# Performance work log

Hardware: AMD Instinct MI355X
Metric: run time of the kernel (lower is better)

The kernel has to match this reference:

```python
"""Two layers of a hybrid decoder trunk with parallel head groups (Hymba-style), run for one prompt group and one sample group that share the same weights.

Per layer: x <- x + W_out[ concat( A(h) * silu(zA), B(h) * silu(zB) ) ] with h = RMSNorm(x).
One combined input projection (D_MODEL -> 3*A_WIDTH + 4*B_WIDTH) has its columns partitioned into
  A: u, v, zA  (A_WIDTH each)  chunked causal spatial gating (gMLP SGU), 4 channel groups of 64
  B: q, k, v, zB (B_WIDTH each) dilated sliding-window attention, 12 heads of 64, QK-norm, ALiBi,
     every head uses the three (window, dilation) patterns (128,1), (512,4), (2048,16) over keys gathered
     by stride; the three outputs are merged per head and position with weights proportional to their
     softmax denominators.

Inputs:
  x_prompt (BATCH, SEQ, D_MODEL)            positions 0..SEQ-1
  x_sample (DEC_BATCH, DEC_SEQ, D_MODEL)    positions PAST_LEN..PAST_LEN+DEC_SEQ-1
  cache_k, cache_v (DEPTH, DEC_BATCH, min(WINDOW, PAST_LEN), B_HEADS, HEAD_DIM)  window buffer of the
      last rows (keys stored after QK-norm), row r <-> position PAST_LEN - L + r
  weights: norm_g (DEPTH, D_MODEL), w_in (DEPTH, D_MODEL, PROJ_WIDTH), sgu_g (DEPTH, A_WIDTH),
      w_spatial (DEPTH, A_GROUPS, CHUNK, CHUNK), b_spatial (DEPTH, A_GROUPS, CHUNK),
      q_norm_g (DEPTH, HEAD_DIM), k_norm_g (DEPTH, HEAD_DIM), w_out (DEPTH, MIX_WIDTH, D_MODEL)
Outputs (tuple):
  y_prompt        (BATCH, SEQ, D_MODEL)
  y_sample        (DEC_BATCH, DEC_SEQ, D_MODEL)
  new_k_prompt    (DEPTH, BATCH, min(WINDOW, SEQ), B_HEADS, HEAD_DIM)   last window rows of the prompt
  new_v_prompt    (DEPTH, BATCH, min(WINDOW, SEQ), B_HEADS, HEAD_DIM)
  new_k_sample    (DEPTH, DEC_BATCH, DEC_SEQ, B_HEADS, HEAD_DIM)        rows to append to the window buffer
  new_v_sample    (DEPTH, DEC_BATCH, DEC_SEQ, B_HEADS, HEAD_DIM)
  new_sgu_v_sample (DEPTH, DEC_BATCH, DEC_SEQ, A_WIDTH)                 normalised v rows of the new chunk
"""
import jax, jax.numpy as jnp
from jax import lax

D_MODEL = 1024
BATCH = 1
SEQ = 16384
DEPTH = 2
DEC_BATCH = 32
DEC_SEQ = 1
PAST_LEN = 16384

MIX_WIDTH = D_MODEL
HEAD_DIM = 64
A_WIDTH = MIX_WIDTH // 4
A_GROUPS = A_WIDTH // HEAD_DIM
B_WIDTH = MIX_WIDTH - A_WIDTH
B_HEADS = B_WIDTH // HEAD_DIM
CHUNK = 128
PATTERNS = ((128, 1), (512, 4), (2048, 16))
WINDOW = 2048
Q_BLOCK = 128
_SIZES = (A_WIDTH, A_WIDTH, A_WIDTH, B_WIDTH, B_WIDTH, B_WIDTH, B_WIDTH)
PROJ_WIDTH = sum(_SIZES)
SPLIT_AT = tuple(sum(_SIZES[:i + 1]) for i in range(len(_SIZES) - 1))
EPS = 1e-6


def rms_norm(x, g):
    xf = x.astype(jnp.float32)
    y = xf * lax.rsqrt(jnp.mean(xf * xf, axis=-1, keepdims=True) + EPS)
    return (y * g.astype(jnp.float32)).astype(x.dtype)


def alibi_slopes():
    return 2.0 ** (-8.0 * jnp.arange(1, B_HEADS + 1, dtype=jnp.float32) / B_HEADS)


def chunk_spatial_gate(u, v, sgu_g, w_s, b_s):
    """u, v: (B, T, A_WIDTH); chunks of CHUNK start at row 0 (positions 128-aligned).
    Returns u * (tril(W_s) vn + b) per channel group, and vn (B, T, A_WIDTH)."""
    bn, t, _ = v.shape
    n_chunks = -(-t // CHUNK)
    pad = n_chunks * CHUNK - t
    vn = rms_norm(v, sgu_g)
    vp = jnp.pad(vn, ((0, 0), (0, pad), (0, 0))).reshape(bn, n_chunks, CHUNK, A_GROUPS, HEAD_DIM)
    mask = jnp.tril(jnp.ones((CHUNK, CHUNK), dtype=bool))
    w = jnp.where(mask[None], w_s, jnp.zeros_like(w_s))
    mixed = jnp.einsum('gts,bcsgd->bctgd', w, vp) + b_s.T[None, None, :, :, None]
    mixed = mixed.reshape(bn, n_chunks * CHUNK, A_WIDTH)[:, :t]
    return u * mixed, vn


def dilated_attend(q, k, v, q_idx, slopes):
    """q: (B, Q, H, Dh) normed and scaled; k, v: (B, Tk, H, Dh); q_idx: (Q,) row of each query in k.
    Each pattern gathers keys at rows q_idx - j*dil, j = 0..window/dil, and the three pattern outputs
    are merged with weights proportional to their softmax denominators."""
    outs, lses = [], []
    for win, dil in PATTERNS:
        j = jnp.arange(win // dil + 1)
        idx = q_idx[:, None] - j[None, :] * dil
        valid = idx >= 0
        idxc = jnp.maximum(idx, 0)
        kg = k[:, idxc]
        vg = v[:, idxc]
        s = jnp.einsum('bqhd,bqjhd->bqhj', q, kg, preferred_element_type=jnp.float32)
        dist = (j * dil).astype(jnp.float32)
        s = s - slopes[:, None] * dist[None, :]
        s = jnp.where(valid[None, :, None, :], s, -jnp.inf)
        m = jnp.max(s, axis=-1, keepdims=True)
        p = jnp.exp(s - m)
        den = jnp.sum(p, axis=-1, keepdims=True)
        o = jnp.einsum('bqhj,bqjhd->bqhd', (p / den).astype(v.dtype), vg,
                       preferred_element_type=jnp.float32)
        outs.append(o)
        lses.append((m + jnp.log(den))[..., 0])
    wts = jax.nn.softmax(jnp.stack(lses, axis=0), axis=0)
    out = jnp.einsum('pbqh,pbqhd->bqhd', wts, jnp.stack(outs, axis=0))
    return out.astype(q.dtype)


def mixer_inputs(x, norm_g, w_in, q_g, k_g):
    bn, t, _ = x.shape
    h = rms_norm(x, norm_g)
    p = jnp.einsum('btd,de->bte', h, w_in)
    ua, va, za, q, k, v, zb = jnp.split(p, SPLIT_AT, axis=-1)
    q = rms_norm(q.reshape(bn, t, B_HEADS, HEAD_DIM), q_g) * (HEAD_DIM ** -0.5)
    k = rms_norm(k.reshape(bn, t, B_HEADS, HEAD_DIM), k_g)
    v = v.reshape(bn, t, B_HEADS, HEAD_DIM)
    return ua, va, za, q, k, v, zb


def mixer_output(x, a, za, o, zb, w_out):
    bn, t, _ = x.shape
    a = a * jax.nn.silu(za)
    b = o.reshape(bn, t, B_WIDTH) * jax.nn.silu(zb)
    return x + jnp.einsum('bte,ed->btd', jnp.concatenate([a, b], axis=-1), w_out)


def setup_inputs(seed: int = 0) -> dict:
    key = jax.random.key(seed)
    ks = jax.random.split(key, 12)
    cache_len = min(WINDOW, PAST_LEN)
    f32 = jnp.float32
    return {
        "x_prompt": jax.random.normal(ks[0], (BATCH, SEQ, D_MODEL), f32),
        "x_sample": jax.random.normal(ks[1], (DEC_BATCH, DEC_SEQ, D_MODEL), f32),
        "cache_k": jax.random.normal(ks[2], (DEPTH, DEC_BATCH, cache_len, B_HEADS, HEAD_DIM), f32),
        "cache_v": jax.random.normal(ks[3], (DEPTH, DEC_BATCH, cache_len, B_HEADS, HEAD_DIM), f32),
        "norm_g": 1.0 + 0.02 * jax.random.normal(ks[4], (DEPTH, D_MODEL), f32),
        "w_in": jax.random.normal(ks[5], (DEPTH, D_MODEL, PROJ_WIDTH), f32) * D_MODEL ** -0.5,
        "sgu_g": 1.0 + 0.02 * jax.random.normal(ks[6], (DEPTH, A_WIDTH), f32),
        "w_spatial": jax.random.normal(ks[7], (DEPTH, A_GROUPS, CHUNK, CHUNK), f32) * CHUNK ** -0.5,
        "b_spatial": 0.1 * jax.random.normal(ks[8], (DEPTH, A_GROUPS, CHUNK), f32),
        "q_norm_g": 1.0 + 0.02 * jax.random.normal(ks[9], (DEPTH, HEAD_DIM), f32),
        "k_norm_g": 1.0 + 0.02 * jax.random.normal(ks[10], (DEPTH, HEAD_DIM), f32),
        "w_out": jax.random.normal(ks[11], (DEPTH, MIX_WIDTH, D_MODEL), f32) * MIX_WIDTH ** -0.5,
    }


def reference(x_prompt, x_sample, cache_k, cache_v, norm_g, w_in, sgu_g, w_spatial, b_spatial,
              q_norm_g, k_norm_g, w_out):
    slopes = alibi_slopes()
    xp, xs = x_prompt, x_sample
    bp, tp, _ = xp.shape
    bs, ts, _ = xs.shape
    n_blocks = tp // Q_BLOCK
    keep_p = min(WINDOW, tp)
    cache_len = cache_k.shape[2]
    kp_new, vp_new, ks_new, vs_new, sgu_new = [], [], [], [], []
    for l in range(DEPTH):
        ua, va, za, q, k, v, zb = mixer_inputs(xp, norm_g[l], w_in[l], q_norm_g[l], k_norm_g[l])
        a_out, _ = chunk_spatial_gate(ua, va, sgu_g[l], w_spatial[l], b_spatial[l])
        qb = q.reshape(bp, n_blocks, Q_BLOCK, B_HEADS, HEAD_DIM).transpose(1, 0, 2, 3, 4)

        def attend_block(args, k=k, v=v):
            q_blk, i = args
            q_idx = i * Q_BLOCK + jnp.arange(Q_BLOCK)
            return dilated_attend(q_blk, k, v, q_idx, slopes)

        ob = lax.map(attend_block, (qb, jnp.arange(n_blocks)))
        o = ob.transpose(1, 0, 2, 3, 4).reshape(bp, tp, B_HEADS, HEAD_DIM)
        kp_new.append(k[:, tp - keep_p:])
        vp_new.append(v[:, tp - keep_p:])
        xp = mixer_output(xp, a_out, za, o, zb, w_out[l])

        ua, va, za, q, k, v, zb = mixer_inputs(xs, norm_g[l], w_in[l], q_norm_g[l], k_norm_g[l])
        a_out, vn = chunk_spatial_gate(ua, va, sgu_g[l], w_spatial[l], b_spatial[l])
        k_ext = jnp.concatenate([cache_k[l].astype(k.dtype), k], axis=1)
        v_ext = jnp.concatenate([cache_v[l].astype(v.dtype), v], axis=1)
        o = dilated_attend(q, k_ext, v_ext, cache_len + jnp.arange(ts), slopes)
        ks_new.append(k)
        vs_new.append(v)
        sgu_new.append(vn)
        xs = mixer_output(xs, a_out, za, o, zb, w_out[l])

    new_k_prompt = jnp.stack(kp_new, axis=0)
    new_v_prompt = jnp.stack(vp_new, axis=0)
    new_k_sample = jnp.stack(ks_new, axis=0)
    new_v_sample = jnp.stack(vs_new, axis=0)
    new_sgu_v_sample = jnp.stack(sgu_new, axis=0)
    return (xp, xs, new_k_prompt, new_v_prompt, new_k_sample, new_v_sample, new_sgu_v_sample)
```

## Files before the change

kernel.hip:

```cpp
#include <hip/hip_runtime.h>
#include <hip/hip_cooperative_groups.h>
#include <cstdio>
namespace cg = cooperative_groups;

#define LAS __attribute__((address_space(3)))
typedef unsigned short bf16_t;
typedef short bf16x8 __attribute__((ext_vector_type(8)));
typedef float f32x4 __attribute__((ext_vector_type(4)));
typedef float f32x16 __attribute__((ext_vector_type(16)));
typedef unsigned u32x2 __attribute__((ext_vector_type(2)));
typedef unsigned u32x4 __attribute__((ext_vector_type(4)));

constexpr int D_MODEL = 1024, SEQ = 16384, NS = 32, TTOK = SEQ + NS  , MPAD = 16640, PROJ = 3840, CACHE = 2048;
constexpr int NTHREADS = 512;
constexpr int LDS_BYTES = 150 * 1024;
constexpr int LDS_XB = 128 * 1024;
constexpr int LDS_CTL = 150 * 1024 - 16;
constexpr float LOG2E = 1.4426950408889634f;

constexpr size_t O_YP = 0, O_YS = 16777216, O_KP = O_YS + 32768, O_VP = O_KP + 3145728, O_KS = O_VP + 3145728, O_VS = O_KS + 49152, O_SG = O_VS + 49152;

struct Params {
    const float *x_prompt, *x_sample, *cache_k, *cache_v, *norm_g, *w_in, *sgu_g, *w_sp, *b_sp, *qg, *kg, *w_out;
    float* out;
    unsigned char* ws;
    int phase_lo, phase_hi;
};
constexpr size_t al4k(size_t b) { return (b + 4095) & ~(size_t)4095; }
constexpr size_t WS_WINT = 0;
constexpr size_t WS_WOUTT = WS_WINT + al4k((size_t)2 * PROJ * 1024 * 2);
constexpr size_t WS_HB = WS_WOUTT + al4k((size_t)2 * 1024 * 1024 * 2);
constexpr size_t WS_P = WS_HB + al4k((size_t)MPAD * 1024 * 2);
constexpr size_t WS_VT1 = WS_P + al4k((size_t)MPAD * PROJ * 2);
constexpr size_t WS_VT2 = WS_VT1 + al4k((size_t)768 * SEQ * 2);
constexpr size_t WS_VT3 = WS_VT2 + al4k((size_t)768 * SEQ * 2);
constexpr size_t WS_G = WS_VT3 + al4k((size_t)768 * SEQ * 2);
constexpr size_t WS_X1 = WS_G + al4k((size_t)MPAD * 1024 * 2);
constexpr size_t WS_KF = WS_X1 + al4k((size_t)TTOK * 1024 * 4);
constexpr size_t WS_CTL = WS_KF + 3 * al4k((size_t)768 * SEQ * 2);
constexpr size_t WS_END = WS_CTL + 4096;
#define WSP(p, T, OFF) ((T*)((p).ws + (OFF)))

__device__ __forceinline__ bf16_t f2bf(float f) { unsigned u = __float_as_uint(f); u += 0x7FFFu + ((u >> 16) & 1u); return (bf16_t)(u >> 16); }
__device__ __forceinline__ unsigned pk2(float lo, float hi) { return (unsigned)f2bf(lo) | ((unsigned)f2bf(hi) << 16); }
__device__ __forceinline__ float bf2f(bf16_t b) { return __uint_as_float(((unsigned)b) << 16); }
__device__ __forceinline__ float bflo(unsigned u) { return __uint_as_float(u << 16); }
__device__ __forceinline__ float bfhi(unsigned u) { return __uint_as_float(u & 0xFFFF0000u); }
__device__ __forceinline__ int opaque_tid() { int t = threadIdx.x; asm volatile("" : "+v"(t)); return t; }
__device__ __forceinline__ float silu(float x) { return x / (1.0f + __expf(-x)); }

namespace pg8 {
constexpr int BM = 256, BK = 64, HALF = 128, HTB = HALF * BK * 2, STAGE_BYTES = 8 * HTB, NXCD = 8, WGM = 8;
__device__ __forceinline__ int lds_byte(int r, int c) { const int st = (r >> 4) * 2 + (c >> 5), rr = r & 15, cc = c & 31, ob = rr * 64 + cc * 2; return st * 1024 + (ob ^ (((ob >> 9) & 1) << 5)); }
__device__ __forceinline__ void stage_rc(int b, int& R, int& C) { const int st = b / 1024, sb = b % 1024, swz = sb ^ (((sb >> 9) & 1) << 5); R = (st >> 1) * 16 + swz / 64; C = (st & 1) * 32 + (swz % 64) / 2; }
struct Unit { int pm, pn; };
struct Gemm { const bf16_t* A; const bf16_t* Bt; int K; };

struct Order {
    int nM, nN, nwg, G, c, i0, Loff, pm_add, pn_skip_from, pn_skip_by;
    __device__ bool next(int i, Unit& u) const {
        const long L = (long)(i + i0) * G + c - Loff; if (L < 0 || L >= nwg) return false;
        int wgid = (int)L; { const int q = nwg / NXCD, r = nwg % NXCD, xcd = wgid % NXCD, off = wgid / NXCD; wgid = (xcd < r ? xcd * (q + 1) : r * (q + 1) + (xcd - r) * q) + off; }
        const int nig = WGM * nN, gid = wgid / nig, fm = gid * WGM, gsz = (nM - fm) < WGM ? (nM - fm) : WGM;
        u.pm = fm + ((wgid % nig) % gsz) + pm_add; int pn = (wgid % nig) / gsz; if (pn >= pn_skip_from) pn += pn_skip_by; u.pn = pn; return true;
    }
};

template <class Epi>
__device__ __forceinline__ void gemm_phase(LAS unsigned char* lds, const Gemm g, const Order& S, const Epi& E) {
    const int tid = opaque_tid(), wid = __builtin_amdgcn_readfirstlane(tid >> 6), lane = tid & 63, wr = wid >> 2, wc = wid & 3, fr = lane & 15, fq = lane >> 4;
    const int K = g.K, nt = K / BK;
    unsigned voffA[2], voffB[2];
#pragma unroll
    for (int i = 0; i < 2; ++i) { int R, C; stage_rc(tid * 16 + i * 8192, R, C); const int Rb = Epi::BPERM ? (64 * (R >> 5) + 16 * ((R >> 2) & 3) + 4 * ((R >> 4) & 1) + (R & 3)) : R;
        voffA[i] = (unsigned)(R * K + C) * 2u; voffB[i] = (unsigned)(Rb * K + C) * 2u; }
    const size_t kstep = (size_t)(BK * 2);
    const size_t hstep = (size_t)HALF * K * 2;
    const size_t hstepB = Epi::BPERM ? (size_t)8 * K * 2 : hstep;
    const size_t tstep = 2 * hstep;
    const unsigned ldsw = (unsigned)wid * 1024u;
    const int aoff = lds_byte(wr * 64 + fr, fq * 8), boff = lds_byte(wc * 32 + fr, fq * 8);
#define PG8_SA(b, h) (((b) * 2 + (h)) * HTB)
#define PG8_SB(b, h) ((4 + (b) * 2 + (h)) * HTB)
#define PG8_STAGE(bufoff, gbase, voff) do { _Pragma("unroll") for (int _i = 0; _i < 2; ++_i) \
        __builtin_amdgcn_global_load_lds((const unsigned*)((const char*)(gbase) + (voff)[_i]), (LAS unsigned*)(lds + (bufoff) + ldsw + _i * 8192), 16, 0, 0); } while (0)
#define PG8_LDA(dst, b, h) do { _Pragma("unroll") for (int m = 0; m < 4; ++m) _Pragma("unroll") for (int k = 0; k < 2; ++k) dst[m][k] = *(const LAS bf16x8*)(lds + PG8_SA(b, h) + aoff + m * 2048 + k * 1024); } while (0)
#define PG8_LDB(dst, b, h) do { _Pragma("unroll") for (int n = 0; n < 2; ++n) _Pragma("unroll") for (int k = 0; k < 2; ++k) dst[n][k] = *(const LAS bf16x8*)(lds + PG8_SB(b, h) + boff + n * 2048 + k * 1024); } while (0)
#define PG8_MMA(ai, bj, At, Bt) do { __builtin_amdgcn_s_setprio(1); _Pragma("unroll") for (int m = 0; m < 4; ++m) _Pragma("unroll") for (int n = 0; n < 2; ++n) _Pragma("unroll") for (int k = 0; k < 2; ++k) \
        acc[ai][bj][m][n] = __builtin_amdgcn_mfma_f32_16x16x32_bf16(Bt[n][k], At[m][k], acc[ai][bj][m][n], 0, 0, 0); __builtin_amdgcn_s_setprio(0); } while (0)
#define PG8_WAIT_V(n) asm volatile("s_waitcnt vmcnt(" #n ")" ::: "memory")
#define PG8_WAIT_L(n) asm volatile("s_waitcnt lgkmcnt(" #n ")" ::: "memory")
#define PG8_BAR __builtin_amdgcn_s_barrier()
#define PG8_SCHED __builtin_amdgcn_sched_barrier(0)
    Unit cur, nxt; int ui = 0;
    if (!S.next(0, cur)) return;
    f32x4 acc[2][2][4][2];
#pragma unroll
    for (int a = 0; a < 2; ++a)
#pragma unroll
        for (int b = 0; b < 2; ++b)
#pragma unroll
            for (int m = 0; m < 4; ++m)
#pragma unroll
                for (int n = 0; n < 2; ++n) acc[a][b][m][n] = (f32x4){0.f, 0.f, 0.f, 0.f};
    bf16x8 At[4][2], B0[2][2], B1[2][2];
    const char* cA = (const char*)g.A + (size_t)cur.pm * tstep; const char* cB = (const char*)g.Bt + (size_t)cur.pn * tstep;
    PG8_STAGE(PG8_SB(0, 0), cB, voffB); PG8_STAGE(PG8_SA(0, 0), cA, voffA); PG8_STAGE(PG8_SB(0, 1), cB + hstepB, voffB); PG8_STAGE(PG8_SA(0, 1), cA + hstep, voffA);
    if (wr == 1) PG8_BAR;
    PG8_WAIT_V(4); PG8_BAR;
    PG8_STAGE(PG8_SB(1, 0), cB + kstep, voffB); PG8_STAGE(PG8_SA(1, 0), cA + kstep, voffA); PG8_STAGE(PG8_SB(1, 1), cB + hstepB + kstep, voffB);
    PG8_WAIT_V(6); PG8_BAR;
    for (;;) {
        const bool has_next = S.next(ui + 1, nxt);
        const char* nA = has_next ? (const char*)g.A + (size_t)nxt.pm * tstep : cA; const char* nB = has_next ? (const char*)g.Bt + (size_t)nxt.pn * tstep : cB;
        for (int t = 0; t < nt; t += 2) {
            const bool last = (t == nt - 2);
            const char* a1 = cA + (size_t)(t + 1) * kstep;
            const char* a2 = last ? nA : cA + (size_t)(t + 2) * kstep; const char* b2 = last ? nB : cB + (size_t)(t + 2) * kstep;
            const char* a3 = a2 + kstep; const char* b3 = b2 + kstep;
            PG8_LDB(B0, 0, 0); PG8_SCHED; PG8_LDA(At, 0, 0); PG8_STAGE(PG8_SA(1, 1), a1 + hstep, voffA);
            PG8_WAIT_L(8); PG8_BAR; PG8_WAIT_L(0); PG8_MMA(0, 0, At, B0); PG8_BAR; PG8_SCHED;
            PG8_LDB(B1, 0, 1); PG8_STAGE(PG8_SB(0, 0), b2, voffB);
            PG8_BAR; PG8_WAIT_L(0); PG8_MMA(0, 1, At, B1); PG8_BAR;
            PG8_LDA(At, 0, 1); PG8_STAGE(PG8_SA(0, 0), a2, voffA);
            PG8_BAR; PG8_WAIT_L(0); PG8_MMA(1, 0, At, B0); PG8_BAR; PG8_SCHED;
            PG8_STAGE(PG8_SB(0, 1), b2 + hstepB, voffB);
            PG8_WAIT_V(6); PG8_BAR; PG8_MMA(1, 1, At, B1); PG8_BAR;
            PG8_LDB(B0, 1, 0); PG8_SCHED; PG8_LDA(At, 1, 0); PG8_STAGE(PG8_SA(0, 1), a2 + hstep, voffA);
            PG8_WAIT_L(8); PG8_BAR; PG8_WAIT_L(0); PG8_MMA(0, 0, At, B0); PG8_BAR; PG8_SCHED;
            PG8_LDB(B1, 1, 1); PG8_STAGE(PG8_SB(1, 0), b3, voffB);
            PG8_BAR; PG8_WAIT_L(0); PG8_MMA(0, 1, At, B1); PG8_BAR;
            PG8_LDA(At, 1, 1); PG8_STAGE(PG8_SA(1, 0), a3, voffA);
// ... 115 lines not shown
                    const int hv = fv >> 6, dv = fv & 63, fo = (dv >> 5) * 1024 + (dv & 31) * 8;
                    {
                        u32x4 p0, p1; p0[0] = o0[0]; p0[1] = o0[1]; p0[2] = o1[0]; p0[3] = o1[1]; p1[0] = o0[2]; p1[1] = o0[3]; p1[2] = o1[2]; p1[3] = o1[3];
                        bf16_t* d1 = VT1 + (size_t)(hv * 512 + (t0 >> 5)) * 2048 + ((t0 >> 4) & 1) * 512 + fo;
                        *(u32x4*)d1 = p0; *(u32x4*)(d1 + 256) = p1;
                    }
#pragma unroll
                    for (int e = 0; e < 4; ++e) {
                        u32x2 w2; w2[0] = cvt_pk_bf16(acc[ai][0][m][0][e], acc[ai][0][m][1][e]); w2[1] = cvt_pk_bf16(acc[ai][1][m][0][e], acc[ai][1][m][1][e]);
                        const int si = t0 >> 2, qq = (si >> 2) & 3;
                        *(u32x2*)(VT2 + (size_t)(hv * 512 + e * 128 + (si >> 5)) * 2048 + ((si >> 4) & 1) * 512 + fo + (qq & 1) * 256 + (qq >> 1) * 4) = w2;
                    }
                    *(LAS u32x4*)(xw + fr * 144 + fq * 32) = o0; *(LAS u32x4*)(xw + fr * 144 + fq * 32 + 16) = o1;
#pragma unroll
                    for (int k = 0; k < 4; ++k) {
                        const int id = lane + 64 * k, f2 = id & 15, rho = id >> 4;
                        const LAS unsigned short* srcp = (const LAS unsigned short*)(xw + f2 * 144 + rho * 2);
                        const unsigned a0 = srcp[0], a1 = srcp[16], a2 = srcp[32], a3 = srcp[48];
                        u32x2 w3; w3[0] = a0 | (a1 << 16); w3[1] = a2 | (a3 << 16);
                        const int fv2 = fbase + f2, h2 = fv2 >> 6, d2 = fv2 & 63, si = tw >> 4, qq = (si >> 2) & 3;
                        *(u32x2*)(VT3 + (size_t)(h2 * 512 + rho * 32 + (si >> 5)) * 2048 + ((si >> 4) & 1) * 512 + (d2 >> 5) * 1024 + (d2 & 31) * 8 + (qq & 1) * 256 + (qq >> 1) * 4) = w3;
                    }
                    if (tw >= SEQ - CACHE) {
#pragma unroll
                        for (int bj = 0; bj < 2; ++bj)
#pragma unroll
                            for (int n = 0; n < 2; ++n)
#pragma unroll
                                for (int e = 0; e < 4; ++e) outv_p[(size_t)(t0 + 8 * bj + 4 * n + e - (SEQ - CACHE)) * 768 + fv] = acc[ai][bj][m][n][e];
                    }
                } else if (t0 < TTOK) {
#pragma unroll
                    for (int bj = 0; bj < 2; ++bj)
#pragma unroll
                        for (int n = 0; n < 2; ++n)
#pragma unroll
                            for (int e = 0; e < 4; ++e) outv_s[(size_t)(t0 + 8 * bj + 4 * n + e - SEQ) * 768 + fv] = acc[ai][bj][m][n][e];
                }
            }
    }
};
struct EpiOut {
    static constexpr bool BPERM = true;
    const float* xin; float* xo;
    __device__ __forceinline__ void operator()(const f32x4 (&acc)[2][2][4][2], const Unit& u, int wr, int wc, int fr, int fq) const {
        const int c0 = u.pn * 256 + wc * 64 + 16 * fq;
#pragma unroll
        for (int ai = 0; ai < 2; ++ai)
#pragma unroll
            for (int m = 0; m < 4; ++m) {
                const int r = u.pm * 256 + ai * 128 + wr * 64 + m * 16 + fr;
                const float* xi = xin + (size_t)r * 1024 + c0; float* xop = xo + (size_t)r * 1024 + c0;
                f32x4 x[2][2];
#pragma unroll
                for (int bj = 0; bj < 2; ++bj)
#pragma unroll
                    for (int n = 0; n < 2; ++n) x[bj][n] = *(const f32x4*)(xi + 8 * bj + 4 * n);
#pragma unroll
                for (int bj = 0; bj < 2; ++bj)
#pragma unroll
                    for (int n = 0; n < 2; ++n) *(f32x4*)(xop + 8 * bj + 4 * n) = x[bj][n] + acc[ai][bj][m][n];
            }
    }
};
__device__ void sample_outproj(const Params& p, int layer) {
    const int tid = opaque_tid(), dotid = tid >> 2, sub = tid & 3, row = dotid >> 2;
    const float* xi = layer == 0 ? p.x_sample : WSP(p, float, WS_X1) + (size_t)SEQ * 1024;
    float* xo = layer == 0 ? WSP(p, float, WS_X1) + (size_t)SEQ * 1024 : p.out + O_YS;
    for (int cb = blockIdx.x; cb < 256; cb += gridDim.x) {
        const int col = 4 * cb + (dotid & 3);
        const bf16_t* gp = WSP(p, bf16_t, WS_G) + (size_t)(SEQ + row) * 1024 + sub * 256;
        const bf16_t* wp = WSP(p, bf16_t, WS_WOUTT) + (size_t)layer * 1024 * 1024 + (size_t)col * 1024 + sub * 256;
        float a = 0.f;
#pragma unroll 8
        for (int i = 0; i < 32; ++i) {
            const u32x4 gv = *(const u32x4*)(gp + 8 * i), wv = *(const u32x4*)(wp + 8 * i);
#pragma unroll
            for (int j = 0; j < 4; ++j) a += bflo(gv[j]) * bflo(wv[j]) + bfhi(gv[j]) * bfhi(wv[j]);
        }
        a += __shfl_xor(a, 1); a += __shfl_xor(a, 2);
        if (sub == 0) xo[(size_t)row * 1024 + col] = xi[(size_t)row * 1024 + col] + a;
    }
}
__device__ void transpose_tile(const float* __restrict__ src, bf16_t* __restrict__ dst, int K, int N, int tile_id, float* tile) {
    const int tilesN = N / 64, kb = (tile_id / tilesN) * 64, nb = (tile_id % tilesN) * 64, tid = opaque_tid();
    { const int n = tid & 63, k0 = tid >> 6;
#pragma unroll
      for (int i = 0; i < 8; ++i) { const int k = k0 + 8 * i; tile[k * 65 + n] = src[(size_t)(kb + k) * N + nb + n]; } }
    __syncthreads();
    { const int k = tid & 63, n0 = tid >> 6;
#pragma unroll
      for (int i = 0; i < 8; ++i) { const int n = n0 + 8 * i; dst[(size_t)(nb + n) * K + kb + k] = f2bf(tile[k * 65 + n]); } }
    __syncthreads();
}

__device__ void rmsnorm_rows(const Params& p, int layer) {
    const int tid = opaque_tid(), lane = tid & 63, wg = blockIdx.x * 8 + (tid >> 6), nw = gridDim.x * 8;
    const float* g = p.norm_g + layer * 1024;
    for (int row = wg; row < TTOK; row += nw) {
        const float* src = layer == 0 ? (row < SEQ ? p.x_prompt + (size_t)row * 1024 : p.x_sample + (size_t)(row - SEQ) * 1024) : WSP(p, float, WS_X1) + (size_t)row * 1024;
        f32x4 v[4]; float ss = 0.f;
#pragma unroll
        for (int i = 0; i < 4; ++i) { v[i] = *(const f32x4*)(src + i * 256 + lane * 4); ss += v[i][0] * v[i][0] + v[i][1] * v[i][1] + v[i][2] * v[i][2] + v[i][3] * v[i][3]; }
#pragma unroll
        for (int o = 32; o >= 1; o >>= 1) ss += __shfl_xor(ss, o);
        const float rstd = rsqrtf(ss * (1.0f / 1024.0f) + 1e-6f);
#pragma unroll
        for (int i = 0; i < 4; ++i) { const f32x4 gv = *(const f32x4*)(g + i * 256 + lane * 4); const f32x4 y = v[i] * rstd * gv;
            u32x2 o; o[0] = pk2(y[0], y[1]); o[1] = pk2(y[2], y[3]); *(u32x2*)(WSP(p, bf16_t, WS_HB) + (size_t)row * 1024 + i * 256 + lane * 4) = o; }
    }
}

struct KVf { bf16x8 k[4]; bf16x8 v[2][2]; };
struct TileGeom { int pat, tt, kt, qb, ldil; };
__device__ __forceinline__ TileGeom tile_geom(int it, int w) {
    TileGeom g; g.pat = it >= 20 ? 2 : (it >= 10 ? 1 : 0); const int rem = it - 10 * g.pat; g.tt = rem >= 5 ? 1 : 0; g.kt = rem - 5 * g.tt;
    const int tl = w + 8 * g.tt; g.qb = g.pat == 0 ? 32 * tl : (g.pat == 1 ? 128 * (tl >> 2) + (tl & 3) : tl); g.ldil = 2 * g.pat; return g;
}
__device__ __forceinline__ void load_kv(KVf& f, const bf16_t* __restrict__ kfh  , const bf16_t* __restrict__ vfh  , int it, int w, int T0) {
    const TileGeom g = tile_geom(it, w);
    const int dil = 1 << g.ldil, qbase = T0 + g.qb, vidx0 = qbase >> g.ldil, res = qbase & (dil - 1), kk0 = -128 + 32 * g.kt;
    int tile = (vidx0 + kk0) >> 5; tile = tile < 0 ? 0 : tile;
    const size_t off = (size_t)g.pat * ((size_t)768 * SEQ) + (size_t)(res * (512 >> g.ldil) + tile) * 2048;
    const bf16_t* kp = kfh + off; const bf16_t* vp = vfh + off;
#pragma unroll
    for (int s = 0; s < 4; ++s) f.k[s] = *(const bf16x8*)(kp + 512 * s);
#pragma unroll
    for (int mt = 0; mt < 2; ++mt)
#pragma unroll
        for (int s2 = 0; s2 < 2; ++s2) f.v[mt][s2] = *(const bf16x8*)(vp + (mt * 2 + s2) * 512);
}
template <bool MASK>
__device__ __forceinline__ void attn_tile(const KVf& f, const bf16x8 (&qf)[4], f32x16& O0, f32x16& O1, float& den, float dsl, float base, int kk0, int vidx0, int c, int hh) {
    f32x16 S;
#pragma unroll
    for (int r = 0; r < 16; ++r) S[r] = fmaf(dsl, (float)((r & 3) + 8 * (r >> 2)), base);
#pragma unroll
    for (int s = 0; s < 4; ++s) S = __builtin_amdgcn_mfma_f32_32x32x16_bf16(f.k[s], qf[s], S, 0, 0, 0);
#pragma unroll
    for (int r = 0; r < 16; ++r) {
        float pv = __builtin_amdgcn_exp2f(S[r]);
        if (MASK) { const int kk = kk0 + (r & 3) + 8 * (r >> 2) + 4 * hh; const int dd = c - kk; const bool valid = (dd >= 0) && (dd <= 128) && (vidx0 + kk >= 0); pv = valid ? pv : 0.f; }
        den += pv; S[r] = pv;
    }
#pragma unroll
    for (int s2 = 0; s2 < 2; ++s2) {
        u32x4 pw;
#pragma unroll
        for (int j = 0; j < 4; ++j) pw[j] = cvt_pk_bf16(S[8 * s2 + 2 * j], S[8 * s2 + 2 * j + 1]);
        const bf16x8 pf = __builtin_bit_cast(bf16x8, pw);
        O0 = __builtin_amdgcn_mfma_f32_32x32x16_bf16(f.v[0][s2], pf, O0, 0, 0, 0);
        O1 = __builtin_amdgcn_mfma_f32_32x32x16_bf16(f.v[1][s2], pf, O1, 0, 0, 0);
    }
}

__device__ void attn_item(const Params& p, int layer, int sb, int h, float* accL, float Mref2) {
    const int tid = opaque_tid(), w = tid >> 6, lane = tid & 63, c = lane & 31, hh = lane >> 5;
    const int T0 = sb * 512;
    const float sl2 = exp2f(-8.0f * (float)(h + 1) / 12.0f) * LOG2E;
    const bf16_t* __restrict__ P = WSP(p, bf16_t, WS_P);
    const bf16_t* __restrict__ qbasep = P + 768 + h * 64 + 8 * hh;
    const bf16_t* __restrict__ kfh = WSP(p, bf16_t, WS_KF) + (size_t)h * (512 * 2048) + lane * 8;
    const bf16_t* __restrict__ vfh = WSP(p, bf16_t, WS_VT1) + (size_t)h * (512 * 2048) + lane * 8;
    KVf f0, f1, f2;
    bf16x8 qf[4];
    f32x16 O0, O1; float den = 0.f;
#pragma unroll
    for (int r = 0; r < 16; ++r) { O0[r] = 0.f; O1[r] = 0.f; }
    { const TileGeom g = tile_geom(0, w); const bf16_t* qp = qbasep + (size_t)(T0 + g.qb + (c << g.ldil)) * PROJ;
#pragma unroll
      for (int s = 0; s < 4; ++s) qf[s] = *(const bf16x8*)(qp + 16 * s); }
    load_kv(f0, kfh, vfh, 0, w, T0);
    load_kv(f1, kfh, vfh, 1, w, T0);
#define ATTN_STEP(FA, FC, IT) { \
        const int it_ = (IT); \
        if (it_ + 2 < 30) load_kv(FC, kfh, vfh, it_ + 2, w, T0); \
        const TileGeom g = tile_geom(it_, w); \
        const int dil = 1 << g.ldil, qbase = T0 + g.qb, vidx0 = qbase >> g.ldil, kk0 = -128 + 32 * g.kt; \
        if (g.kt == 0) { _Pragma("unroll") for (int r = 0; r < 16; ++r) { O0[r] = 0.f; O1[r] = 0.f; } den = 0.f; } \
        const float dsl = sl2 * (float)dil; \
        const float base = dsl * (float)(kk0 - c + 4 * hh) - Mref2; \
        if (g.kt == 0 || g.kt == 4 || vidx0 < 128) attn_tile<true>(FA, qf, O0, O1, den, dsl, base, kk0, vidx0, c, hh); \
        else attn_tile<false>(FA, qf, O0, O1, den, dsl, base, kk0, vidx0, c, hh); \
        if (g.kt == 4) { \
            if (it_ + 1 < 30) { const TileGeom gn = tile_geom(it_ + 1, w); const bf16_t* qp = qbasep + (size_t)(T0 + gn.qb + (c << gn.ldil)) * PROJ; \
                _Pragma("unroll") for (int s = 0; s < 4; ++s) qf[s] = *(const bf16x8*)(qp + 16 * s); } \
            const float dt = den + __shfl_xor(den, 32); \
            float* arow = accL + (g.qb + (c << g.ldil)) * 65; \
            if (g.pat == 0) { \
                _Pragma("unroll") for (int r = 0; r < 16; ++r) { const int d = (r & 3) + 8 * (r >> 2) + 4 * hh; arow[d] = O0[r]; arow[32 + d] = O1[r]; } \
                if (hh == 0) arow[64] = dt; \
            } else { \
// ... 76 lines not shown
        }
    }
    bf16_t* __restrict__ Gp = WSP(p, bf16_t, WS_G);
#pragma unroll
    for (int r = 0; r < 16; ++r) {
        const int tr = 32 * tt + (r & 3) + 8 * (r >> 2) + 4 * hh;
        Gp[(size_t)(R0 + tr) * 1024 + colA] = f2bf(bf2f(uav[r]) * (acc[r] + bv[r]) * silu(bf2f(zav[r])));
    }
    __syncthreads();
}

__device__ void sattn_item(const Params& p, int layer, int b, int h, float* part  , float Mref) {
    const int tid = opaque_tid();
    const float slope = exp2f(-8.0f * (float)(h + 1) / 12.0f);
    const size_t tok = (size_t)(SEQ + b);
    const bf16_t* __restrict__ P = WSP(p, bf16_t, WS_P);
    const float* ck = p.cache_k + ((size_t)(layer * NS + b) * CACHE) * 768 + h * 64;
    const float* cv = p.cache_v + ((size_t)(layer * NS + b) * CACHE) * 768 + h * 64;
    const float* nk = p.out + O_KS + ((size_t)(layer * NS + b)) * 768 + h * 64;
    const float* nv = p.out + O_VS + ((size_t)(layer * NS + b)) * 768 + h * 64;
    const int sub = tid & 15, grp = tid >> 4;
    f32x4 k4[13], v4[13];
#pragma unroll
    for (int it = 0; it < 13; ++it) {
        const int e = it * 32 + grp; const int ee = e < 387 ? e : 0; const int pat = ee >= 258 ? 2 : (ee >= 129 ? 1 : 0); const int j = ee - pat * 129; const int dist = j << (2 * pat);
        const float* kr = dist == 0 ? nk : ck + (size_t)(CACHE - dist) * 768;
        const float* vr = dist == 0 ? nv : cv + (size_t)(CACHE - dist) * 768;
        k4[it] = *(const f32x4*)(kr + sub * 4); v4[it] = *(const f32x4*)(vr + sub * 4);
    }
    f32x4 q4;
    { const u32x2 qv = *(const u32x2*)(P + tok * PROJ + 768 + h * 64 + sub * 4); q4[0] = bflo(qv[0]); q4[1] = bfhi(qv[0]); q4[2] = bflo(qv[1]); q4[3] = bfhi(qv[1]); }
    const float zbv = tid < 64 ? bf2f(P[tok * PROJ + 3072 + h * 64 + tid]) : 0.f;
    f32x4 acc = (f32x4){0.f, 0.f, 0.f, 0.f}; float den = 0.f;
#pragma unroll
    for (int it = 0; it < 13; ++it) {
        const int e = it * 32 + grp; const bool act = e < 387; const int ee = act ? e : 0; const int pat = ee >= 258 ? 2 : (ee >= 129 ? 1 : 0); const int j = ee - pat * 129; const int dist = j << (2 * pat);
        float d = q4[0] * k4[it][0] + q4[1] * k4[it][1] + q4[2] * k4[it][2] + q4[3] * k4[it][3];
        d += __shfl_xor(d, 1); d += __shfl_xor(d, 2); d += __shfl_xor(d, 4); d += __shfl_xor(d, 8);
        const float pe = act ? __builtin_amdgcn_exp2f(d - slope * LOG2E * (float)dist - Mref * LOG2E) : 0.f;
        acc += v4[it] * pe; den += pe;
    }
    *(f32x4*)(part + grp * 68 + sub * 4) = acc; if (sub == 0) part[grp * 68 + 64] = den;
    __syncthreads();
    if (tid < 64) {
        float num = 0.f, dn = 0.f;
#pragma unroll
        for (int k = 0; k < 32; ++k) { num += part[k * 68 + tid]; dn += part[k * 68 + 64]; }
        WSP(p, bf16_t, WS_G)[tok * 1024 + 256 + h * 64 + tid] = f2bf(num / dn * silu(zbv));
    }
    __syncthreads();
}

__device__ void ssgu_item(const Params& p, int layer) {
    const int tid = opaque_tid(), w = tid >> 6, lane = tid & 63;
    const float* sg = p.sgu_g + layer * 256;
    const bf16_t* __restrict__ P = WSP(p, bf16_t, WS_P);
    for (int rr = 0; rr < 4; ++rr) {
        const int b = w * 4 + rr; const size_t tok = (size_t)(SEQ + b);
        const u32x2 v = *(const u32x2*)(P + tok * PROJ + 256 + lane * 4);
        const u32x2 uav = *(const u32x2*)(P + tok * PROJ + lane * 4), zav = *(const u32x2*)(P + tok * PROJ + 512 + lane * 4);
        float f[4] = {bflo(v[0]), bfhi(v[0]), bflo(v[1]), bfhi(v[1])};
        float ss = f[0] * f[0] + f[1] * f[1] + f[2] * f[2] + f[3] * f[3];
#pragma unroll
        for (int o = 32; o >= 1; o >>= 1) ss += __shfl_xor(ss, o);
        const float rstd = rsqrtf(ss * (1.0f / 256.0f) + 1e-6f);
        const int g = lane >> 4;
        const float w00 = p.w_sp[(size_t)(layer * 4 + g) * 128 * 128], b0 = p.b_sp[(size_t)(layer * 4 + g) * 128];
        const float ua[4] = {bflo(uav[0]), bfhi(uav[0]), bflo(uav[1]), bfhi(uav[1])}, za[4] = {bflo(zav[0]), bfhi(zav[0]), bflo(zav[1]), bfhi(zav[1])};
        const f32x4 gv = *(const f32x4*)(sg + lane * 4);
        f32x4 vn; float o[4];
#pragma unroll
        for (int e = 0; e < 4; ++e) { vn[e] = f[e] * rstd * gv[e]; o[e] = ua[e] * (w00 * vn[e] + b0) * silu(za[e]); }
        *(f32x4*)(p.out + O_SG + ((size_t)(layer * NS + b)) * 256 + lane * 4) = vn;
        u32x2 go; go[0] = pk2(o[0], o[1]); go[1] = pk2(o[2], o[3]);
        *(u32x2*)(WSP(p, bf16_t, WS_G) + tok * 1024 + lane * 4) = go;
    }
    __syncthreads();
}

__global__ void __launch_bounds__(NTHREADS, 2) hymba_fwd(Params p) {
    extern __shared__ __attribute__((aligned(16))) unsigned char shm[];
    cg::grid_group grid = cg::this_grid();
    const int G = gridDim.x, c = blockIdx.x;
    for (int ph = p.phase_lo; ph < p.phase_hi; ++ph) {
        if (ph > p.phase_lo) grid.sync();
        const int layer = ph >> 2, kind = ph & 3;
#ifdef DUP_KIND
        for (int rep = 0; rep < ((kind == DUP_KIND) ? 2 : 1); ++rep) {
            if (rep) __syncthreads();
#endif
        if (kind == 0) {
            if (layer == 0) {
                if (c == 0 && threadIdx.x < 8) WSP(p, int, WS_CTL)[threadIdx.x] = 0;
                float* tile = (float*)shm;
                for (int t = c; t < 2432; t += G) {
                    int tt = t; const int l = tt / 1216; tt -= l * 1216;
                    if (tt < 960) transpose_tile(p.w_in + (size_t)l * 1024 * PROJ, WSP(p, bf16_t, WS_WINT) + (size_t)l * PROJ * 1024, 1024, PROJ, tt, tile);
                    else transpose_tile(p.w_out + (size_t)l * 1024 * 1024, WSP(p, bf16_t, WS_WOUTT) + (size_t)l * 1024 * 1024, 1024, 1024, tt - 960, tile);
                }
            }
            rmsnorm_rows(p, layer);
        } else if (kind == 1) {
            LAS unsigned char* lds = (LAS unsigned char*)shm;
            const bf16_t* W = WSP(p, bf16_t, WS_WINT) + (size_t)layer * PROJ * 1024;
            {
                pg8::Order S; S.nM = 65; S.nN = 12; S.nwg = 780; S.G = G; S.c = c; S.i0 = 0; S.Loff = 0; S.pm_add = 0; S.pn_skip_from = 9; S.pn_skip_by = 3;
                pg8::Gemm g; g.A = WSP(p, bf16_t, WS_HB); g.Bt = W; g.K = 1024;
                EpiIn E; E.P = WSP(p, bf16_t, WS_P); E.KF = WSP(p, bf16_t, WS_KF); E.qg = p.qg + layer * 64; E.kg = p.kg + layer * 64; E.outk_p = p.out + O_KP + (size_t)layer * CACHE * 768; E.outk_s = p.out + O_KS + (size_t)layer * NS * 768;
                pg8::gemm_phase<EpiIn>(lds, g, S, E);
            }
            {
                pg8::Order S; S.nM = 3; S.nN = 65; S.nwg = 195; S.G = G; S.c = c; S.i0 = c < 780 ? (780 - c + G - 1) / G : 0; S.Loff = 780; S.pm_add = 9; S.pn_skip_from = 1 << 30; S.pn_skip_by = 0;
                pg8::Gemm g; g.A = W; g.Bt = WSP(p, bf16_t, WS_HB); g.K = 1024;
                EpiV E; E.VT1 = WSP(p, bf16_t, WS_VT1); E.VT2 = WSP(p, bf16_t, WS_VT2); E.VT3 = WSP(p, bf16_t, WS_VT3); E.outv_p = p.out + O_VP + (size_t)layer * CACHE * 768; E.outv_s = p.out + O_VS + (size_t)layer * NS * 768;
                E.xb = lds + LDS_XB;
                pg8::gemm_phase<EpiV>(lds, g, S, E);
            }
        } else if (kind == 2) {
            float gq = 0.f, gk = 0.f;
            for (int i = 0; i < 64; ++i) { gq = fmaxf(gq, fabsf(p.qg[layer * 64 + i])); gk = fmaxf(gk, fabsf(p.kg[layer * 64 + i])); }
            const float Mref = 8.2f * gq * gk;
            int* ctr = WSP(p, int, WS_CTL) + layer
#ifdef DUP_KIND
                + 2 * rep
#endif
                ;
            volatile int* slot = (volatile int*)(shm + LDS_CTL);
            if (threadIdx.x == 0) *slot = atomicAdd(ctr, 1);
            __syncthreads();
            int item = *slot;
            while (item < 1281) {
                __syncthreads();
                int nxt = 0;
                if (threadIdx.x == 0) nxt = atomicAdd(ctr, 1);
#ifdef DUP_ATTN
                if (item < 384) attn_item(p, layer, item / 12, item % 12, (float*)shm, Mref * LOG2E);
#endif
#ifdef DUP_SATTN
                if (item >= 384 && item < 768) sattn_item(p, layer, (item - 384) / 12, (item - 384) % 12, (float*)shm, Mref);
#endif
#ifdef DUP_SGU
                if (item >= 768 && item < 1280) sgu_item(p, layer, (item - 768) >> 2, (item - 768) & 3, (bf16_t*)shm);
#endif
                if (item < 384) attn_item(p, layer, item / 12, item % 12, (float*)shm, Mref * LOG2E);
                else if (item < 768) sattn_item(p, layer, (item - 384) / 12, (item - 384) % 12, (float*)shm, Mref);
                else if (item < 1280) sgu_item(p, layer, (item - 768) >> 2, (item - 768) & 3, (bf16_t*)shm);
                else ssgu_item(p, layer);
                if (threadIdx.x == 0) *slot = nxt;
                __syncthreads();
                item = *slot;
            }
        } else {
            LAS unsigned char* lds = (LAS unsigned char*)shm;
            pg8::Order S; S.nM = 64; S.nN = 4; S.nwg = 256; S.G = G; S.c = c; S.i0 = 0; S.Loff = 0; S.pm_add = 0; S.pn_skip_from = 1 << 30; S.pn_skip_by = 0;
            pg8::Gemm g; g.A = WSP(p, bf16_t, WS_G); g.Bt = WSP(p, bf16_t, WS_WOUTT) + (size_t)layer * 1024 * 1024; g.K = 1024;
            EpiOut E;
            if (layer == 0) { E.xin = p.x_prompt; E.xo = WSP(p, float, WS_X1); }
            else { E.xin = WSP(p, float, WS_X1); E.xo = p.out + O_YP; }
            pg8::gemm_phase<EpiOut>(lds, g, S, E);
            sample_outproj(p, layer);
        }
#ifdef DUP_KIND
        }
#endif
    }
}

#ifndef SINGLE_LAUNCH
#define SINGLE_LAUNCH 1
#endif
extern "C" void kernel_launch(void* const* d_in, const int* in_sizes, int n_in, void* d_out, int out_size, void* d_ws, size_t ws_size, hipStream_t stream) {
    static int grid = 0;
    if (grid == 0) {
        int dev = 0, cus = 0, per_cu = 0;
        hipGetDevice(&dev);
        hipDeviceGetAttribute(&cus, hipDeviceAttributeMultiprocessorCount, dev);
        if (hipFuncSetAttribute((const void*)hymba_fwd, hipFuncAttributeMaxDynamicSharedMemorySize, LDS_BYTES) != hipSuccess) { fprintf(stderr, "hipFuncSetAttribute failed\n"); grid = -1; return; }
        if (hipOccupancyMaxActiveBlocksPerMultiprocessor(&per_cu, (const void*)hymba_fwd, NTHREADS, LDS_BYTES) != hipSuccess || per_cu < 1) { fprintf(stderr, "occupancy query: %d\n", per_cu); per_cu = 1; }
        (void)hipGetLastError();
        if (per_cu > 1) per_cu = 1;
        grid = cus * per_cu;
    }
    if (grid < 0) return;
    Params p{};
    p.x_prompt = (const float*)d_in[0]; p.x_sample = (const float*)d_in[1]; p.cache_k = (const float*)d_in[2]; p.cache_v = (const float*)d_in[3];
    p.norm_g = (const float*)d_in[4]; p.w_in = (const float*)d_in[5]; p.sgu_g = (const float*)d_in[6]; p.w_sp = (const float*)d_in[7]; p.b_sp = (const float*)d_in[8];
    p.qg = (const float*)d_in[9]; p.kg = (const float*)d_in[10]; p.w_out = (const float*)d_in[11];
    p.out = (float*)d_out;
    p.ws = (unsigned char*)d_ws;
    if (ws_size < WS_END) { fprintf(stderr, "workspace too small\n"); return; }
#if SINGLE_LAUNCH
    p.phase_lo = 0; p.phase_hi = 8;
    void* args[] = {&p};
    hipError_t e = hipLaunchCooperativeKernel((const void*)hymba_fwd, dim3(grid), dim3(NTHREADS), args, LDS_BYTES, stream);
    if (e != hipSuccess) fprintf(stderr, "cooperative launch failed: %s (grid %d)\n", hipGetErrorString(e), grid);
#else
    for (int ph = 0; ph < 8; ++ph) { p.phase_lo = ph; p.phase_hi = ph + 1; hipLaunchKernelGGL(hymba_fwd, dim3(grid), dim3(NTHREADS), LDS_BYTES, stream, p); }
#endif
}
```

Measured before the change: 1.030 ms.

## Replace grid sync with hierarchical XCD barrier and restructure transpose, norm, scheduling

Replaces cooperative grid.sync between phases with a two-level atomic barrier that first counts blocks per XCD and then across XCDs, with a spin timeout. The weight transpose is merged into one software-pipelined loop that writes packed bf16 pairs. RMSNorm is batched four rows per wave with the gamma loads hoisted. The attention work queue is split into per-XCD sub-counters with stealing and a new item ordering. It also adds probe macros for phase schedule and extra syncs. The intent is cheaper synchronisation and better locality, at the cost of a custom barrier whose correctness depends on the spin and timeout logic.

```diff
diff --git a/kernel.hip b/kernel.hip
--- a/kernel.hip
+++ b/kernel.hip
@@ -24,7 +24,8 @@
     const float *x_prompt, *x_sample, *cache_k, *cache_v, *norm_g, *w_in, *sgu_g, *w_sp, *b_sp, *qg, *kg, *w_out;
     float* out;
     unsigned char* ws;
-    int phase_lo, phase_hi;
+    unsigned long long sched;
+    int nsteps, extra_syncs;
 };
 constexpr size_t al4k(size_t b) { return (b + 4095) & ~(size_t)4095; }
 constexpr size_t WS_WINT = 0;
@@ -38,7 +39,8 @@
 constexpr size_t WS_X1 = WS_G + al4k((size_t)MPAD * 1024 * 2);
 constexpr size_t WS_KF = WS_X1 + al4k((size_t)TTOK * 1024 * 4);
 constexpr size_t WS_CTL = WS_KF + 3 * al4k((size_t)768 * SEQ * 2);
-constexpr size_t WS_END = WS_CTL + 4096;
+constexpr size_t WS_BAR = WS_CTL + 4096;
+constexpr size_t WS_END = WS_BAR + 16384;
 #define WSP(p, T, OFF) ((T*)((p).ws + (OFF)))
 
 __device__ __forceinline__ bf16_t f2bf(float f) { unsigned u = __float_as_uint(f); u += 0x7FFFu + ((u >> 16) & 1u); return (bf16_t)(u >> 16); }
@@ -48,6 +50,75 @@
 __device__ __forceinline__ float bfhi(unsigned u) { return __uint_as_float(u & 0xFFFF0000u); }
 __device__ __forceinline__ int opaque_tid() { int t = threadIdx.x; asm volatile("" : "+v"(t)); return t; }
 __device__ __forceinline__ float silu(float x) { return x / (1.0f + __expf(-x)); }
+
+#define XB_TMO      128
+#define XB_XCNT(j)  (256  + 64 * (j))
+#define XB_XSUB(j)  (1280 + 64 * (j))
+#define XB_XGEN(j)  (2304 + 64 * (j))
+#define XB_TOP      3328
+#define XB_TOPGEN   3392
+#define XCD_BAR_WORDS 3456
+#define XB_SPIN_CAP (1u << 18)
+
+__device__ __forceinline__ unsigned xb_ld(unsigned* p)              { return __hip_atomic_load(p, __ATOMIC_RELAXED, __HIP_MEMORY_SCOPE_AGENT); }
+__device__ __forceinline__ unsigned xb_add(unsigned* p, unsigned v) { return __hip_atomic_fetch_add(p, v, __ATOMIC_RELAXED, __HIP_MEMORY_SCOPE_AGENT); }
+__device__ __forceinline__ unsigned xb_xcc_id() { return (unsigned)__builtin_amdgcn_s_getreg((3 << 11) | 20) & 0xFu; }
+#define XB_SPIN(cond, bar) do { unsigned _sp = 0; while (cond) { __builtin_amdgcn_s_sleep(1); \
+    if ((++_sp & 255u) == 0u) { if (xb_ld(&(bar)[XB_TMO])) break; if (_sp > XB_SPIN_CAP) { atomicAdd(&(bar)[XB_TMO], 1u); break; } } } } while (0)
+
+struct XcdBarrier {
+    unsigned* bar; unsigned x;
+    volatile LAS unsigned* st;
+};
+
+__device__ __forceinline__ XcdBarrier xcd_barrier_post(unsigned* bar, volatile LAS unsigned* st) {
+    XcdBarrier b; b.bar = bar; b.x = xb_xcc_id(); b.st = st;
+    if (threadIdx.x == 0) (void)xb_add(&bar[XB_XCNT(b.x)], 1u);
+    return b;
+}
+__device__ __forceinline__ void xcd_barrier_complete(unsigned* bar, unsigned x, unsigned& nloc, unsigned& nx) {
+    const unsigned G = gridDim.x * gridDim.y * gridDim.z;
+    unsigned sum, cnt, mine, sp = 0u;
+    for (;;) {
+        sum = 0u; cnt = 0u; mine = 0u;
+#pragma unroll
+        for (unsigned j = 0; j < 16; ++j) { const unsigned c = xb_ld(&bar[XB_XCNT(j)]); sum += c; cnt += (c > 0u) ? 1u : 0u; mine = (j == x) ? c : mine; }
+        if (sum == G) break;
+        __builtin_amdgcn_s_sleep(1);
+        if ((++sp & 255u) == 0u) { if (xb_ld(&bar[XB_TMO])) break; if (sp > XB_SPIN_CAP) { atomicAdd(&bar[XB_TMO], 1u); break; } }
+    }
+    nloc = mine > 0u ? mine : 1u; nx = cnt > 0u ? cnt : 1u;
+}
+
+__device__ __forceinline__ void xcd_barrier(const XcdBarrier& b) {
+    asm volatile("s_waitcnt vmcnt(0)" ::: "memory");
+    __syncthreads();
+    if (threadIdx.x == 0) {
+        unsigned* bar = b.bar;
+        __builtin_amdgcn_s_waitcnt(0);
+        unsigned nloc = b.st[0], nx = b.st[1];
+        if (nloc == 0u) { xcd_barrier_complete(bar, b.x, nloc, nx); b.st[0] = nloc; b.st[1] = nx; }
+        const unsigned old = xb_add(&bar[XB_XSUB(b.x)], 1u);
+        const unsigned gen = old / nloc;
+        if (old + 1u == (gen + 1u) * nloc) {
+            __builtin_amdgcn_fence(__ATOMIC_RELEASE, "agent");
+            asm volatile("s_waitcnt vmcnt(0)" ::: "memory");
+            const unsigned og = xb_add(&bar[XB_TOP], 1u);
+            const unsigned tg = og / nx;
+            if (og + 1u == (tg + 1u) * nx) xb_add(&bar[XB_TOPGEN], 1u);
+            else XB_SPIN(xb_ld(&bar[XB_TOPGEN]) == tg, bar);
+            __builtin_amdgcn_fence(__ATOMIC_ACQUIRE, "agent");
+            xb_add(&bar[XB_XGEN(b.x)], 1u);
+            asm volatile("s_waitcnt vmcnt(0)" ::: "memory");
+        } else {
+            XB_SPIN(xb_ld(&bar[XB_XGEN(b.x)]) == gen, bar);
+            __builtin_amdgcn_fence(__ATOMIC_ACQUIRE, "agent");
+            asm volatile("s_waitcnt vmcnt(0)" ::: "memory");
+        }
+    }
+    __syncthreads();
+}
+
 
 namespace pg8 {
 constexpr int BM = 256, BK = 64, HALF = 128, HTB = HALF * BK * 2, STAGE_BYTES = 8 * HTB, NXCD = 8, WGM = 8;
@@ -329,32 +400,67 @@
         if (sub == 0) xo[(size_t)row * 1024 + col] = xi[(size_t)row * 1024 + col] + a;
     }
 }
-__device__ void transpose_tile(const float* __restrict__ src, bf16_t* __restrict__ dst, int K, int N, int tile_id, float* tile) {
-    const int tilesN = N / 64, kb = (tile_id / tilesN) * 64, nb = (tile_id % tilesN) * 64, tid = opaque_tid();
-    { const int n = tid & 63, k0 = tid >> 6;
-#pragma unroll
-      for (int i = 0; i < 8; ++i) { const int k = k0 + 8 * i; tile[k * 65 + n] = src[(size_t)(kb + k) * N + nb + n]; } }
-    __syncthreads();
-    { const int k = tid & 63, n0 = tid >> 6;
-#pragma unroll
-      for (int i = 0; i < 8; ++i) { const int n = n0 + 8 * i; dst[(size_t)(nb + n) * K + kb + k] = f2bf(tile[k * 65 + n]); } }
-    __syncthreads();
+__device__ __forceinline__ void tp_src(const Params& p, int t, const float*& src, bf16_t*& dst, int& N, int& kb, int& nb) {
+    const int l = t / 1216; int tt = t - l * 1216;
+    if (tt < 960) { src = p.w_in + (size_t)l * 1024 * PROJ; dst = WSP(p, bf16_t, WS_WINT) + (size_t)l * PROJ * 1024; N = PROJ; }
+    else { tt -= 960; src = p.w_out + (size_t)l * 1024 * 1024; dst = WSP(p, bf16_t, WS_WOUTT) + (size_t)l * 1024 * 1024; N = 1024; }
+    const int tilesN = N / 64; kb = (tt / tilesN) * 64; nb = (tt % tilesN) * 64;
+}
+__device__ void transpose_all(const Params& p, float* tile) {
+    const int tid = opaque_tid(), G = gridDim.x;
+    const int n = tid & 63, k0 = tid >> 6;
+    float v[8];
+    int t = blockIdx.x;
+    if (t < 2432) { const float* src; bf16_t* dst; int N, kb, nb; tp_src(p, t, src, dst, N, kb, nb);
+#pragma unroll
+        for (int i = 0; i < 8; ++i) v[i] = src[(size_t)(kb + k0 + 8 * i) * N + nb + n]; }
+    for (; t < 2432; t += G) {
+        const float* src; bf16_t* dst; int N, kb, nb; tp_src(p, t, src, dst, N, kb, nb);
+#pragma unroll
+        for (int i = 0; i < 8; ++i) tile[(k0 + 8 * i) * 65 + n] = v[i];
+        if (t + G < 2432) { const float* src2; bf16_t* dst2; int N2, kb2, nb2; tp_src(p, t + G, src2, dst2, N2, kb2, nb2);
+#pragma unroll
+            for (int i = 0; i < 8; ++i) v[i] = src2[(size_t)(kb2 + k0 + 8 * i) * N2 + nb2 + n]; }
+        __syncthreads();
+        {
+            const int kp = (tid & 31) * 2, n0 = tid >> 5;
+#pragma unroll
+            for (int i = 0; i < 4; ++i) { const int nn = n0 + 16 * i; *(unsigned*)(dst + (size_t)(nb + nn) * 1024 + kb + kp) = cvt_pk_bf16(tile[kp * 65 + nn], tile[(kp + 1) * 65 + nn]); }
+        }
+        __syncthreads();
+    }
 }
 
 __device__ void rmsnorm_rows(const Params& p, int layer) {
     const int tid = opaque_tid(), lane = tid & 63, wg = blockIdx.x * 8 + (tid >> 6), nw = gridDim.x * 8;
     const float* g = p.norm_g + layer * 1024;
-    for (int row = wg; row < TTOK; row += nw) {
-        const float* src = layer == 0 ? (row < SEQ ? p.x_prompt + (size_t)row * 1024 : p.x_sample + (size_t)(row - SEQ) * 1024) : WSP(p, float, WS_X1) + (size_t)row * 1024;
-        f32x4 v[4]; float ss = 0.f;
-#pragma unroll
-        for (int i = 0; i < 4; ++i) { v[i] = *(const f32x4*)(src + i * 256 + lane * 4); ss += v[i][0] * v[i][0] + v[i][1] * v[i][1] + v[i][2] * v[i][2] + v[i][3] * v[i][3]; }
-#pragma unroll
-        for (int o = 32; o >= 1; o >>= 1) ss += __shfl_xor(ss, o);
-        const float rstd = rsqrtf(ss * (1.0f / 1024.0f) + 1e-6f);
-#pragma unroll
-        for (int i = 0; i < 4; ++i) { const f32x4 gv = *(const f32x4*)(g + i * 256 + lane * 4); const f32x4 y = v[i] * rstd * gv;
-            u32x2 o; o[0] = pk2(y[0], y[1]); o[1] = pk2(y[2], y[3]); *(u32x2*)(WSP(p, bf16_t, WS_HB) + (size_t)row * 1024 + i * 256 + lane * 4) = o; }
+    f32x4 gv[4];
+#pragma unroll
+    for (int i = 0; i < 4; ++i) gv[i] = *(const f32x4*)(g + i * 256 + lane * 4);
+    for (int row0 = wg; row0 < TTOK; row0 += 4 * nw) {
+        f32x4 v[4][4];
+#pragma unroll
+        for (int k = 0; k < 4; ++k) {
+            int row = row0 + k * nw; row = row < TTOK ? row : row0;
+            const float* src = layer == 0 ? (row < SEQ ? p.x_prompt + (size_t)row * 1024 : p.x_sample + (size_t)(row - SEQ) * 1024) : WSP(p, float, WS_X1) + (size_t)row * 1024;
+#pragma unroll
+            for (int i = 0; i < 4; ++i) v[k][i] = *(const f32x4*)(src + i * 256 + lane * 4);
+        }
+#pragma unroll
+        for (int k = 0; k < 4; ++k) {
+            const int row = row0 + k * nw;
+            float ss = 0.f;
+#pragma unroll
+            for (int i = 0; i < 4; ++i) ss += v[k][i][0] * v[k][i][0] + v[k][i][1] * v[k][i][1] + v[k][i][2] * v[k][i][2] + v[k][i][3] * v[k][i][3];
+#pragma unroll
+            for (int o = 32; o >= 1; o >>= 1) ss += __shfl_xor(ss, o);
+            const float rstd = rsqrtf(ss * (1.0f / 1024.0f) + 1e-6f);
+            if (row < TTOK) {
+#pragma unroll
+                for (int i = 0; i < 4; ++i) { const f32x4 y = v[k][i] * rstd * gv[i];
+                    u32x2 o; o[0] = cvt_pk_bf16(y[0], y[1]); o[1] = cvt_pk_bf16(y[2], y[3]); *(u32x2*)(WSP(p, bf16_t, WS_HB) + (size_t)row * 1024 + i * 256 + lane * 4) = o; }
+            }
+        }
     }
 }
 
@@ -597,22 +703,18 @@
     extern __shared__ __attribute__((aligned(16))) unsigned char shm[];
     cg::grid_group grid = cg::this_grid();
     const int G = gridDim.x, c = blockIdx.x;
-    for (int ph = p.phase_lo; ph < p.phase_hi; ++ph) {
-        if (ph > p.phase_lo) grid.sync();
+    volatile LAS unsigned* xst = (volatile LAS unsigned*)((LAS unsigned char*)shm + LDS_CTL + 8);
+    if (threadIdx.x == 0) { xst[0] = 0u; xst[1] = 0u; }
+    __syncthreads();
+    (void)xcd_barrier_post(WSP(p, unsigned, WS_BAR), xst);
+    for (int step = 0; step < p.nsteps; ++step) {
+        if (step > 0) { XcdBarrier xb; xb.bar = WSP(p, unsigned, WS_BAR); xb.x = xb_xcc_id(); xb.st = (volatile LAS unsigned*)((LAS unsigned char*)shm + LDS_CTL + 8); xcd_barrier(xb); }
+        const int ph = (int)((p.sched >> (4 * step)) & 15ull);
         const int layer = ph >> 2, kind = ph & 3;
-#ifdef DUP_KIND
-        for (int rep = 0; rep < ((kind == DUP_KIND) ? 2 : 1); ++rep) {
-            if (rep) __syncthreads();
-#endif
         if (kind == 0) {
             if (layer == 0) {
-                if (c == 0 && threadIdx.x < 8) WSP(p, int, WS_CTL)[threadIdx.x] = 0;
-                float* tile = (float*)shm;
-                for (int t = c; t < 2432; t += G) {
-                    int tt = t; const int l = tt / 1216; tt -= l * 1216;
-                    if (tt < 960) transpose_tile(p.w_in + (size_t)l * 1024 * PROJ, WSP(p, bf16_t, WS_WINT) + (size_t)l * PROJ * 1024, 1024, PROJ, tt, tile);
-                    else transpose_tile(p.w_out + (size_t)l * 1024 * 1024, WSP(p, bf16_t, WS_WOUTT) + (size_t)l * 1024 * 1024, 1024, 1024, tt - 960, tile);
-                }
+                { const int t0_ = opaque_tid(); if (c == 0 && t0_ < 256) WSP(p, int, WS_CTL)[t0_] = 0; }
+                transpose_all(p, (float*)shm);
             }
             rmsnorm_rows(p, layer);
         } else if (kind == 1) {
@@ -635,29 +737,21 @@
             float gq = 0.f, gk = 0.f;
             for (int i = 0; i < 64; ++i) { gq = fmaxf(gq, fabsf(p.qg[layer * 64 + i])); gk = fmaxf(gk, fabsf(p.kg[layer * 64 + i])); }
             const float Mref = 8.2f * gq * gk;
-            int* ctr = WSP(p, int, WS_CTL) + layer
-#ifdef DUP_KIND
-                + 2 * rep
-#endif
-                ;
+            int* ctr = WSP(p, int, WS_CTL) + step * 16;
             volatile int* slot = (volatile int*)(shm + LDS_CTL);
-            if (threadIdx.x == 0) *slot = atomicAdd(ctr, 1);
+            int qsteal = 0;
+            auto fetch = [&]() -> int {
+                while (qsteal < 8) { const int q = (c + qsteal) & 7; const int idx = atomicAdd(ctr + q, 1); if (idx < 48) return q * 48 + idx; ++qsteal; }
+                return 384 + atomicAdd(ctr + 8, 1);
+            };
+            if (threadIdx.x == 0) *slot = fetch();
             __syncthreads();
             int item = *slot;
             while (item < 1281) {
                 __syncthreads();
                 int nxt = 0;
-                if (threadIdx.x == 0) nxt = atomicAdd(ctr, 1);
-#ifdef DUP_ATTN
-                if (item < 384) attn_item(p, layer, item / 12, item % 12, (float*)shm, Mref * LOG2E);
-#endif
-#ifdef DUP_SATTN
-                if (item >= 384 && item < 768) sattn_item(p, layer, (item - 384) / 12, (item - 384) % 12, (float*)shm, Mref);
-#endif
-#ifdef DUP_SGU
-                if (item >= 768 && item < 1280) sgu_item(p, layer, (item - 768) >> 2, (item - 768) & 3, (bf16_t*)shm);
-#endif
-                if (item < 384) attn_item(p, layer, item / 12, item % 12, (float*)shm, Mref * LOG2E);
+                if (threadIdx.x == 0) nxt = fetch();
+                if (item < 384) attn_item(p, layer, item & 31, item >> 5, (float*)shm, Mref * LOG2E);
                 else if (item < 768) sattn_item(p, layer, (item - 384) / 12, (item - 384) % 12, (float*)shm, Mref);
                 else if (item < 1280) sgu_item(p, layer, (item - 768) >> 2, (item - 768) & 3, (bf16_t*)shm);
                 else ssgu_item(p, layer);
@@ -675,10 +769,8 @@
             pg8::gemm_phase<EpiOut>(lds, g, S, E);
             sample_outproj(p, layer);
         }
-#ifdef DUP_KIND
-        }
-#endif
-    }
+    }
+    for (int i = 0; i < p.extra_syncs; ++i) grid.sync();
 }
 
 #ifndef SINGLE_LAUNCH
@@ -705,11 +797,19 @@
     p.ws = (unsigned char*)d_ws;
     if (ws_size < WS_END) { fprintf(stderr, "workspace too small\n"); return; }
 #if SINGLE_LAUNCH
-    p.phase_lo = 0; p.phase_hi = 8;
+#ifndef PROBE_SCHED
+#define PROBE_SCHED 0x76543210ull
+#define PROBE_NSTEPS 8
+#endif
+#ifndef PROBE_SYNCS
+#define PROBE_SYNCS 0
+#endif
+    p.sched = PROBE_SCHED; p.nsteps = PROBE_NSTEPS; p.extra_syncs = PROBE_SYNCS;
+    (void)hipMemsetAsync((unsigned char*)d_ws + WS_BAR, 0, XCD_BAR_WORDS * sizeof(unsigned), stream);
     void* args[] = {&p};
     hipError_t e = hipLaunchCooperativeKernel((const void*)hymba_fwd, dim3(grid), dim3(NTHREADS), args, LDS_BYTES, stream);
     if (e != hipSuccess) fprintf(stderr, "cooperative launch failed: %s (grid %d)\n", hipGetErrorString(e), grid);
 #else
-    for (int ph = 0; ph < 8; ++ph) { p.phase_lo = ph; p.phase_hi = ph + 1; hipLaunchKernelGGL(hymba_fwd, dim3(grid), dim3(NTHREADS), LDS_BYTES, stream, p); }
+    for (int ph = 0; ph < 8; ++ph) { p.sched = (unsigned long long)ph; p.nsteps = 1; p.extra_syncs = 0; hipLaunchKernelGGL(hymba_fwd, dim3(grid), dim3(NTHREADS), LDS_BYTES, stream, p); }
 #endif
 }
```

New measurement: 873.1 us. 15.3% less time.
